# Optimization experiments

Hardware: AMD Instinct MI355X
Metric: run time of the kernel (lower is better)

## Reference

```python
import jax, jax.numpy as jnp
from jax import lax

D_MODEL = 1024
BATCH = 8
SEQ = 2048
DEPTH = 1
DEC_BATCH = 128
DEC_SEQ = 8

M_HEADS = 4
M_HEAD_DIM = D_MODEL // M_HEADS
M_WIDTH = M_HEADS * M_HEAD_DIM
CONV_W = 4
G_HEADS = 4
G_DK = D_MODEL // (2 * G_HEADS)
G_DV = D_MODEL // G_HEADS
G_KW = G_HEADS * G_DK
G_VW = G_HEADS * G_DV
G_RANK = 16
G_TAU = 16.0
D_FF = 2816
CHUNK = 64
EPS = 1e-6


IN_SPLITS = (M_WIDTH, M_WIDTH, M_WIDTH, 2 * M_HEADS, G_KW, G_KW, G_VW, G_VW, G_RANK, D_MODEL, D_MODEL)
IN_WIDTH = 3 * M_WIDTH + 2 * M_HEADS + 2 * G_KW + 2 * G_VW + G_RANK + 2 * D_MODEL


def _rmsnorm(x, g):
    xf = x.astype(jnp.float32)
    y = xf * lax.rsqrt(jnp.mean(xf * xf, axis=-1, keepdims=True) + EPS)
    return (y * g.astype(jnp.float32)).astype(x.dtype)


def _head_norm(h, g, dtype):
    y = h * lax.rsqrt(jnp.mean(h * h, axis=-1, keepdims=True) + EPS)
    B, H, T, d = h.shape
    y = y.transpose(0, 2, 1, 3).reshape(B, T, H * d)
    return (y * g.astype(jnp.float32)).astype(dtype)


def _swiglu(h, w_up, w_down):
    a, g = jnp.split(h @ w_up, 2, axis=-1)
    return (jax.nn.silu(g) * a) @ w_down


def _causal_conv(u, buf, w, b):
    full = jnp.concatenate([buf.astype(u.dtype), u], axis=1)
    T = u.shape[1]
    y = b
    for j in range(CONV_W):
        y = y + full[:, j:j + T] * w[j]
    return y, full[:, full.shape[1] - (CONV_W - 1):]


def _chunk_len(T):
    return CHUNK if T % CHUNK == 0 else T


def _to_chunks(a, L):
    B, H, T = a.shape[:3]
    a = a.reshape(B, H, T // L, L, *a.shape[3:])
    return jnp.moveaxis(a, 2, 0)


def _mlstm_scan(q, k, v, ig, lf, C0, n0, m0):
    B, H, T, d = q.shape
    L = _chunk_len(T)
    xs = tuple(_to_chunks(a, L) for a in (q, k, v, ig, lf))
    causal = jnp.tril(jnp.ones((L, L), dtype=bool))

    def step(carry, inp):
        C, n, m = carry
        qb, kb, vb, ib, fb = inp
        b = jnp.cumsum(fb, axis=-1)
        m_t = b + jnp.maximum(m[..., None], lax.cummax(ib - b, axis=2))
        inter = jnp.exp(b + m[..., None] - m_t)
        logD = b[..., :, None] - b[..., None, :] + ib[..., None, :] - m_t[..., :, None]
        Dm = jnp.exp(jnp.where(causal, logD, -jnp.inf))
        s = jnp.einsum('bhtd,bhsd->bhts', qb, kb) * Dm
        num = inter[..., None] * jnp.einsum('bhtd,bhed->bhte', qb, C) + jnp.einsum('bhts,bhse->bhte', s, vb)
        den = inter * jnp.einsum('bhtd,bhd->bht', qb, n) + jnp.sum(s, axis=-1)
        h = num / jnp.maximum(jnp.abs(den), jnp.exp(-m_t))[..., None]
        m_L = m_t[..., -1]
        w = jnp.exp(b[..., -1:] - b + ib - m_L[..., None])
        decay = jnp.exp(b[..., -1] + m - m_L)
        C_new = decay[..., None, None] * C + jnp.einsum('bhs,bhse,bhsd->bhed', w, vb, kb)
        n_new = decay[..., None] * n + jnp.einsum('bhs,bhsd->bhd', w, kb)
        return (C_new, n_new, m_L), h

    (C, n, m), hc = lax.scan(step, (C0, n0, m0), xs)
    h = jnp.moveaxis(hc, 0, 2).reshape(B, H, T, d)
    return h, C, n, m


def _gla_scan(q, k, v, la, S0):
    B, H, T, _ = q.shape
    dv = v.shape[-1]
    L = _chunk_len(T)
    xs = tuple(_to_chunks(a, L) for a in (q, k, v, la))
    causal = jnp.tril(jnp.ones((L, L), dtype=bool))[:, :, None]

    def step(S, inp):
        qb, kb, vb, ab = inp
        A = jnp.cumsum(ab, axis=2)
        inter = jnp.einsum('bhtd,bhde->bhte', qb * jnp.exp(A), S)
        diff = jnp.where(causal, A[:, :, :, None, :] - A[:, :, None, :, :], -jnp.inf)
        att = jnp.einsum('bhtd,bhtsd,bhsd->bhts', qb, jnp.exp(diff), kb)
        o = inter + jnp.einsum('bhts,bhse->bhte', att, vb)
        A_L = A[:, :, -1]
        S_new = jnp.exp(A_L)[..., None] * S + jnp.einsum('bhsd,bhse->bhde', kb * jnp.exp(A_L[:, :, None] - A), vb)
        return S_new, o

    S, oc = lax.scan(step, S0, xs)
    o = jnp.moveaxis(oc, 0, 2).reshape(B, H, T, dv)
    return o, S


def _mixer(h, conv_buf, C0, n0, m0, S0, W, l):
    B, T, _ = h.shape
    dt = h.dtype
    f32 = jnp.float32
    proj = h @ W['w_in'][l]
    idx, acc = [], 0
    for wdt in IN_SPLITS[:-1]:
        acc += wdt
        idx.append(acc)
    u_m, v_m, o_m, if_m, q_g, k_g, v_g, r_g, a_g, g_a, g_b = jnp.split(proj, idx, axis=-1)

    c, conv_new = _causal_conv(u_m, conv_buf, W['conv_w'][l], W['conv_b'][l])
    ch = jax.nn.silu(c).reshape(B, T, M_HEADS, M_HEAD_DIM)
    q = jnp.einsum('bthd,hde->bhte', ch, W['w_mq'][l]).astype(f32)
    k = (jnp.einsum('bthd,hde->bhte', ch, W['w_mk'][l]) * (M_HEAD_DIM ** -0.5)).astype(f32)
    v = v_m.reshape(B, T, M_HEADS, M_HEAD_DIM).transpose(0, 2, 1, 3).astype(f32)
    gates = (if_m.reshape(B, T, 2, M_HEADS) + W['b_if'][l]).astype(f32)
    ig = gates[:, :, 0].transpose(0, 2, 1)
    lf = jax.nn.log_sigmoid(gates[:, :, 1]).transpose(0, 2, 1)
    hm, C, n, m = _mlstm_scan(q, k, v, ig, lf, C0.astype(f32), n0.astype(f32), m0.astype(f32))
    hm = jax.nn.sigmoid(o_m) * _head_norm(hm, W['g_mhead'][l], dt)

    qg = (q_g.reshape(B, T, G_HEADS, G_DK).transpose(0, 2, 1, 3) * (G_DK ** -0.5)).astype(f32)
    kg = k_g.reshape(B, T, G_HEADS, G_DK).transpose(0, 2, 1, 3).astype(f32)
    vg = v_g.reshape(B, T, G_HEADS, G_DV).transpose(0, 2, 1, 3).astype(f32)
    la = jax.nn.log_sigmoid((a_g @ W['w_a2'][l] + W['b_a'][l]).astype(f32)) / G_TAU
    la = la.reshape(B, T, G_HEADS, G_DK).transpose(0, 2, 1, 3)
    og, S = _gla_scan(qg, kg, vg, la, S0.astype(f32))
    og = jax.nn.silu(r_g) * _head_norm(og, W['g_ghead'][l], dt)

    y = jax.nn.sigmoid(g_a) * (hm @ W['w_pa'][l]) + jax.nn.sigmoid(g_b) * (og @ W['w_pb'][l])
    out = y @ W['w_o'][l]
    return out, conv_new.astype(dt), C.astype(dt), n.astype(dt), m.astype(dt), S.astype(dt)


def _trunk(x, st_conv, st_C, st_n, st_m, st_S, W):
    convs, Cs, ns, ms, Ss = [], [], [], [], []
    for l in range(DEPTH):
        x = x + 0.5 * _swiglu(_rmsnorm(x, W['g_ffn1'][l]), W['w_ffn1_up'][l], W['w_ffn1_down'][l])
        mix, cv, C, n, m, S = _mixer(_rmsnorm(x, W['g_mix'][l]), st_conv[l], st_C[l], st_n[l], st_m[l], st_S[l], W, l)
        x = x + mix
        x = x + 0.5 * _swiglu(_rmsnorm(x, W['g_ffn2'][l]), W['w_ffn2_up'][l], W['w_ffn2_down'][l])
        convs.append(cv); Cs.append(C); ns.append(n); ms.append(m); Ss.append(S)
    y = _rmsnorm(x, W['g_final'])
    return y, jnp.stack(convs), jnp.stack(Cs), jnp.stack(ns), jnp.stack(ms), jnp.stack(Ss)


def setup_inputs(seed: int = 0) -> dict:
    key = jax.random.key(seed)
    ks = iter(jax.random.split(key, 40))
    nrm = lambda shape, s: jax.random.normal(next(ks), shape, jnp.float32) * s
    gain = lambda shape: 1.0 + nrm(shape, 0.05)
    f_bias = jnp.linspace(3.0, 6.0, M_HEADS, dtype=jnp.float32)
    b_if = jnp.stack([nrm((DEPTH, M_HEADS), 0.1), f_bias + nrm((DEPTH, M_HEADS), 0.1)], axis=1)
    return {
        "x_prompt": nrm((BATCH, SEQ, D_MODEL), 1.0),
        "x_sample": nrm((DEC_BATCH, DEC_SEQ, D_MODEL), 1.0),
        "state_conv": nrm((DEPTH, DEC_BATCH, CONV_W - 1, M_WIDTH), 1.0),
        "state_mlstm_C": nrm((DEPTH, DEC_BATCH, M_HEADS, M_HEAD_DIM, M_HEAD_DIM), 0.1),
        "state_mlstm_n": nrm((DEPTH, DEC_BATCH, M_HEADS, M_HEAD_DIM), 0.1),
        "state_mlstm_m": nrm((DEPTH, DEC_BATCH, M_HEADS), 1.0),
        "state_gla_S": nrm((DEPTH, DEC_BATCH, G_HEADS, G_DK, G_DV), 0.1),
        "g_ffn1": gain((DEPTH, D_MODEL)),
        "w_ffn1_up": nrm((DEPTH, D_MODEL, 2 * D_FF), D_MODEL ** -0.5),
        "w_ffn1_down": nrm((DEPTH, D_FF, D_MODEL), D_FF ** -0.5),
        "g_mix": gain((DEPTH, D_MODEL)),
        "w_in": nrm((DEPTH, D_MODEL, IN_WIDTH), D_MODEL ** -0.5),
        "conv_w": nrm((DEPTH, CONV_W, M_WIDTH), CONV_W ** -0.5),
        "conv_b": nrm((DEPTH, M_WIDTH), 0.02),
        "w_mq": nrm((DEPTH, M_HEADS, M_HEAD_DIM, M_HEAD_DIM), M_HEAD_DIM ** -0.5),
        "w_mk": nrm((DEPTH, M_HEADS, M_HEAD_DIM, M_HEAD_DIM), M_HEAD_DIM ** -0.5),
        "b_if": b_if,
        "g_mhead": gain((DEPTH, M_WIDTH)),
        "w_a2": nrm((DEPTH, G_RANK, G_KW), G_RANK ** -0.5),
        "b_a": nrm((DEPTH, G_KW), 0.1),
        "g_ghead": gain((DEPTH, G_VW)),
        "w_pa": nrm((DEPTH, M_WIDTH, D_MODEL), M_WIDTH ** -0.5),
        "w_pb": nrm((DEPTH, G_VW, D_MODEL), G_VW ** -0.5),
        "w_o": nrm((DEPTH, D_MODEL, D_MODEL), D_MODEL ** -0.5),
        "g_ffn2": gain((DEPTH, D_MODEL)),
        "w_ffn2_up": nrm((DEPTH, D_MODEL, 2 * D_FF), D_MODEL ** -0.5),
        "w_ffn2_down": nrm((DEPTH, D_FF, D_MODEL), D_FF ** -0.5),
        "g_final": gain((D_MODEL,)),
    }


def reference(x_prompt, x_sample, state_conv, state_mlstm_C, state_mlstm_n, state_mlstm_m, state_gla_S,
              g_ffn1, w_ffn1_up, w_ffn1_down, g_mix, w_in, conv_w, conv_b, w_mq, w_mk, b_if, g_mhead,
              w_a2, b_a, g_ghead, w_pa, w_pb, w_o, g_ffn2, w_ffn2_up, w_ffn2_down, g_final):
    W = {
        'g_ffn1': g_ffn1, 'w_ffn1_up': w_ffn1_up, 'w_ffn1_down': w_ffn1_down, 'g_mix': g_mix,
        'w_in': w_in, 'conv_w': conv_w, 'conv_b': conv_b, 'w_mq': w_mq, 'w_mk': w_mk, 'b_if': b_if,
        'g_mhead': g_mhead, 'w_a2': w_a2, 'b_a': b_a, 'g_ghead': g_ghead, 'w_pa': w_pa, 'w_pb': w_pb,
        'w_o': w_o, 'g_ffn2': g_ffn2, 'w_ffn2_up': w_ffn2_up, 'w_ffn2_down': w_ffn2_down, 'g_final': g_final,
    }
    B = x_prompt.shape[0]
    dt = x_prompt.dtype
    z_conv = jnp.zeros((DEPTH, B, CONV_W - 1, M_WIDTH), dt)
    z_C = jnp.zeros((DEPTH, B, M_HEADS, M_HEAD_DIM, M_HEAD_DIM), dt)
    z_n = jnp.zeros((DEPTH, B, M_HEADS, M_HEAD_DIM), dt)
    z_m = jnp.zeros((DEPTH, B, M_HEADS), dt)
    z_S = jnp.zeros((DEPTH, B, G_HEADS, G_DK, G_DV), dt)
    y_prompt, conv_p, C_p, n_p, m_p, S_p = _trunk(x_prompt, z_conv, z_C, z_n, z_m, z_S, W)
    y_sample, conv_s, C_s, n_s, m_s, S_s = _trunk(x_sample, state_conv, state_mlstm_C, state_mlstm_n,
                                                  state_mlstm_m, state_gla_S, W)
    return (y_prompt, y_sample, conv_p, C_p, n_p, m_p, S_p, conv_s, C_s, n_s, m_s, S_s)
```

## Files before the change

kernel.hip:

```cpp
#include <hip/hip_runtime.h>
#include <cstdio>
#include <cstdint>
#include <hip/hip_cooperative_groups.h>
namespace cg = cooperative_groups;
namespace mk {
#define LAS __attribute__((address_space(3)))
#define GAS __attribute__((address_space(1)))
typedef unsigned short bf16_t;
typedef short bf16x8 __attribute__((ext_vector_type(8)));
typedef float f32x4 __attribute__((ext_vector_type(4)));
typedef float f32x2 __attribute__((ext_vector_type(2)));
typedef unsigned u32x4 __attribute__((ext_vector_type(4)));
typedef unsigned u32x2 __attribute__((ext_vector_type(2)));

constexpr int D = 1024, FF = 2816, T_P = 16384, T_S = 1024, T = T_P + T_S, SEQ = 2048, NB = 8, DEC_B = 128, DEC_T = 8;
constexpr int NH = 4, HD = 256, GDK = 128, GDV = 256, GKW = 512, INW = 8216;
constexpr int NWAVES = 8, NTHR = 512;
constexpr float EPS = 1e-6f;
constexpr int NCH_P = T_P / 64;
constexpr int NGRP = T / 64;

__device__ __forceinline__ unsigned f2bf(float f) { unsigned u = __builtin_bit_cast(unsigned, f); return (u + 0x7fffu + ((u >> 16) & 1u)) >> 16; }
__device__ __forceinline__ unsigned pk2(float lo, float hi) { return f2bf(lo) | (f2bf(hi) << 16); }
__device__ __forceinline__ float bf2f(unsigned short b) { return __builtin_bit_cast(float, (unsigned)b << 16); }
// ... 118 lines not shown
#define PG8_ABASE(u) ((const char*)((u).seg ? g.A1 : g.A0) + ((size_t)(u).z * g.zA) * 2 + (size_t)(u).pm * 2 * hstepA)
#define PG8_BBASE(u) ((const char*)((u).seg ? g.B1 : g.B0) + ((size_t)(u).z * g.zB) * 2 + (size_t)(u).pn * 2 * hstepB)
    Unit cur, nxt; int ui = 0;
    if (!S.next(0, cur)) return;
    f32x4 acc[2][2][4][2];
#pragma unroll
    for (int a = 0; a < 2; ++a)
#pragma unroll
        for (int b = 0; b < 2; ++b)
#pragma unroll
            for (int m = 0; m < 4; ++m)
#pragma unroll
                for (int n = 0; n < 2; ++n) acc[a][b][m][n] = (f32x4){0.f, 0.f, 0.f, 0.f};
    bf16x8 At[4][2], B0[2][2], B1[2][2];
    const char* cA = PG8_ABASE(cur); const char* cB = PG8_BBASE(cur);
    PG8_STAGE(PG8_SB(0, 0), cB, voffB); PG8_STAGE(PG8_SB(0, 1), cB + hstepB, voffB); PG8_STAGE(PG8_SA(0, 0), cA, voffA); PG8_STAGE(PG8_SA(0, 1), cA + hstepA, voffA);
    if (wr == 1) PG8_BAR;
    PG8_WAIT_V(2); PG8_BAR;
    PG8_STAGE(PG8_SB(1, 0), cB + kstep, voffB); PG8_STAGE(PG8_SA(1, 0), cA + kstep, voffA); PG8_STAGE(PG8_SB(1, 1), cB + hstepB + kstep, voffB);
    PG8_WAIT_V(6); PG8_BAR;
    for (;;) {
        const bool has_next = S.next(ui + 1, nxt);
        const char* nA = has_next ? PG8_ABASE(nxt) : cA; const char* nB = has_next ? PG8_BBASE(nxt) : cB;
        for (int t = 0; t < nt; t += 2) {
            const bool last = (t == nt - 2);
            const char* a1 = cA + (size_t)(t + 1) * kstep;
            const char* a2 = last ? nA : cA + (size_t)(t + 2) * kstep; const char* b2 = last ? nB : cB + (size_t)(t + 2) * kstep;
            const char* a3 = a2 + kstep; const char* b3 = b2 + kstep;
            PG8_LDB(B0, 0, 0); PG8_LDB(B1, 0, 1); PG8_SCHED; PG8_LDA(At, 0, 0); PG8_STAGE(PG8_SA(1, 1), a1 + hstepA, voffA);
            PG8_WAIT_V(8); PG8_WAIT_L(0); PG8_BAR; PG8_MMA(0, 0, At, B0); PG8_MMA(0, 1, At, B1); PG8_BAR; PG8_SCHED;
            PG8_LDA(At, 0, 1); PG8_STAGE(PG8_SB(0, 0), b2, voffB); PG8_STAGE(PG8_SB(0, 1), b2 + hstepB, voffB); PG8_STAGE(PG8_SA(0, 0), a2, voffA);
            PG8_WAIT_V(8); PG8_WAIT_L(0); PG8_BAR; PG8_MMA(1, 0, At, B0); PG8_MMA(1, 1, At, B1); PG8_BAR; PG8_SCHED;
            PG8_LDB(B0, 1, 0); PG8_LDB(B1, 1, 1); PG8_SCHED; PG8_LDA(At, 1, 0); PG8_STAGE(PG8_SA(0, 1), a2 + hstepA, voffA);
            PG8_WAIT_V(8); PG8_WAIT_L(0); PG8_BAR; PG8_MMA(0, 0, At, B0); PG8_MMA(0, 1, At, B1); PG8_BAR; PG8_SCHED;
            PG8_LDA(At, 1, 1); PG8_STAGE(PG8_SB(1, 0), b3, voffB); PG8_STAGE(PG8_SB(1, 1), b3 + hstepB, voffB); PG8_STAGE(PG8_SA(1, 0), a3, voffA);
            PG8_WAIT_V(8); PG8_WAIT_L(0); PG8_BAR; PG8_MMA(1, 0, At, B0); PG8_MMA(1, 1, At, B1); PG8_BAR; PG8_SCHED;
        }
        if (wr == 0) PG8_BAR;
        if constexpr (Epi::NEEDS_RS) {
            if (tid < 256) { const float* q_ = E.SSQ + (size_t)((cur.seg ? cur.pn : cur.pm) * 256 + tid) * 16; const f32x4 a_ = *(const f32x4*)q_, b_ = *(const f32x4*)(q_ + 4), c_ = *(const f32x4*)(q_ + 8), d_ = *(const f32x4*)(q_ + 12);
                const float s_ = ((a_.x + a_.y) + (a_.z + a_.w)) + ((b_.x + b_.y) + (b_.z + b_.w)) + ((c_.x + c_.y) + (c_.z + c_.w)) + ((d_.x + d_.y) + (d_.z + d_.w));
                ((LAS float*)(lds + STAGE_BYTES))[tid] = 1.f / sqrtf(s_ * (1.f / 1024.f) + 1e-6f); }
            PG8_WAIT_L(0); PG8_BAR; asm volatile("" ::: "memory");
        }
        E(acc, cur, wr, wc, fr, fq, (const LAS float*)(lds + STAGE_BYTES));
        if (!has_next) break;
#pragma unroll
        for (int a = 0; a < 2; ++a)
#pragma unroll
            for (int b = 0; b < 2; ++b)
#pragma unroll
                for (int m = 0; m < 4; ++m)
#pragma unroll
                    for (int n = 0; n < 2; ++n) acc[a][b][m][n] = (f32x4){0.f, 0.f, 0.f, 0.f};
        cur = nxt; cA = nA; cB = nB; ++ui;
        if (wr == 1) PG8_BAR;
    }
    PG8_WAIT_V(0);
    PG8_BAR;
// ... 21 lines not shown
constexpr size_t W_UP2 = W_O + (size_t)D * D * 2, W_DN2 = W_UP2 + (size_t)2 * FF * D * 2, W_END = W_DN2 + (size_t)D * FF * 2;
static_assert(W_END <= 61 * MiB, "weights");
constexpr size_t WS_XBF = 61 * MiB;
constexpr size_t WS_MISC = WS_XBF + SZ_TD2;
constexpr size_t M_SSQ = WS_MISC;
constexpr size_t M_GATES = M_SSQ + (size_t)T * 16 * 4;
constexpr size_t M_SC = M_GATES + (size_t)T * 32 * 4;
constexpr size_t M_EAL = M_SC + (size_t)5 * NH * T * 4;
constexpr size_t M_DEN = M_EAL + (size_t)384 * GKW * 4;
constexpr size_t M_END = M_DEN + (size_t)T * 4 * 4;
static_assert(M_END <= WS_MISC + 6 * MiB, "misc");
constexpr size_t WS_ACT = WS_MISC + 6 * MiB;
constexpr size_t A_Q = WS_ACT, A_K = A_Q + SZ_TD2, A_QT = A_K + SZ_TD2;
constexpr size_t WS_SIG = WS_ACT + 94 * MiB;
constexpr size_t S_SIGO = WS_SIG, S_SILUR = S_SIGO + SZ_TD2, S_SIGA = S_SILUR + SZ_TD2, S_SIGB = S_SIGA + SZ_TD2;
constexpr size_t WS_VT = WS_SIG + 4 * SZ_TD2;
constexpr size_t WS_KT = WS_VT + 2 * SZ_TD2;
constexpr size_t WS_G = WS_KT + SZ_TD2;
constexpr size_t G_KT = WS_G, G_KTT = WS_G + SZ_TD2 / 2;
constexpr size_t WS_HN = WS_G + SZ_TD2;
constexpr size_t WS_END = WS_HN + SZ_TD2;
static_assert(A_QT + SZ_TD2 / 2 <= WS_SIG && WS_END <= 502 * MiB, "ws map");
constexpr size_t O_YP = 0, O_YS = 16777216, O_CONVP = 17825792, O_CP = 17850368, O_NP = 19947520, O_MP = 19955712, O_SP = 19955744, O_CONVS = 21004320, O_CS = 21397536, O_NS = 54951968, O_MS = 55083040, O_SS = 55083552, O_END = 71860768;
constexpr size_t DO_U = O_CS * 4, DO_QG = DO_U + SZ_TD2, DO_KG = DO_QG + SZ_TD2 / 2, DO_CH = DO_KG + SZ_TD2 / 2;
static_assert(DO_CH + SZ_TD2 <= O_NS * 4, "d_out temporaries");

struct P {
    const float* in[28]; float* out; unsigned char* ws;
};
#define WSP(T_, off) ((T_*)(p.ws + (off)))
#define DOP(T_, off) ((T_*)((unsigned char*)p.out + (off)))

__device__ __forceinline__ int win_src(int n) {
    if (n < 1024) return n;
    if (n < 2048) return 2048 + (n - 1024);
    if (n < 2560) return 3080 + (n - 2048);
    if (n < 3072) return 3592 + (n - 2560);
    if (n < 4096) return 5128 + (n - 3072);
    if (n < 5120) return 6168 + (n - 4096);
    if (n < 6144) return 7192 + (n - 5120);
    if (n < 6400) { const int j = n - 6144; return j < 8 ? 3072 + j : (j < 24 ? 6152 + (j - 8) : -1); }
    if (n < 7424) return 1024 + (n - 6400);
    return 4104 + (n - 7424);
}
__device__ __forceinline__ int up_src(int n) { const int t = n >> 8, r = n & 255; return (r >> 7) * FF + t * 128 + (r & 127); }
template <int MAP>
// ... 51 lines not shown
    }
}
__device__ __forceinline__ float row_rs(const float* SSQ, int row) {
    const f32x4* q = (const f32x4*)(SSQ + (size_t)row * 16); const f32x4 a = q[0], b = q[1], c = q[2], d = q[3];
    const float s = ((a.x + a.y) + (a.z + a.w)) + ((b.x + b.y) + (b.z + b.w)) + ((c.x + c.y) + (c.z + c.w)) + ((d.x + d.y) + (d.z + d.w));
    return 1.f / sqrtf(s * (1.f / D) + EPS);
}

typedef pg8::Unit Unit;
#define EPI_ARGS const f32x4 (&acc)[2][2][4][2], const Unit& u, int wr, int wc, int fr, int fq, const LAS float* rst
struct EpiUp { static constexpr bool NEEDS_RS = true; const float* SSQ; bf16_t* ACT;
    __device__ __forceinline__ void operator()(EPI_ARGS) const {
        const int row0 = u.pm * 256 + wr * 64 + fr, col0 = u.pn * 128 + wc * 32 + 8 * fq;
#pragma unroll
        for (int ai = 0; ai < 2; ++ai)
#pragma unroll
            for (int m = 0; m < 4; ++m) { const int row = row0 + ai * 128 + m * 16; const float rs = rst[wr * 64 + fr + ai * 128 + m * 16]; u32x4 w; unsigned* wp = (unsigned*)&w;
#pragma unroll
                for (int n = 0; n < 2; ++n) { const f32x4 a = acc[ai][0][m][n] * rs, g = acc[ai][1][m][n] * rs;
                    wp[2 * n] = pk2(silu_(g[0]) * a[0], silu_(g[1]) * a[1]); wp[2 * n + 1] = pk2(silu_(g[2]) * a[2], silu_(g[3]) * a[3]); }
                *(u32x4*)(ACT + (size_t)row * FF + col0) = w; }
    }
};
template <bool WB> struct EpiRes { static constexpr bool NEEDS_RS = false; const float* xi_p; const float* xi_s; float* xo; bf16_t* XBo; float* SSQ; float alpha;
    __device__ __forceinline__ void operator()(EPI_ARGS) const {
        const int row0 = u.pm * 256 + wr * 64 + fr; const float* xi = u.pm < T_P / 256 ? xi_p : xi_s;
#pragma unroll
        for (int ai = 0; ai < 2; ++ai)
#pragma unroll
            for (int m = 0; m < 4; ++m) { const int row = row0 + ai * 128 + m * 16; float ss = 0.f;
#pragma unroll
                for (int bj = 0; bj < 2; ++bj) { const int col = u.pn * 256 + bj * 128 + wc * 32 + 8 * fq; const size_t off = (size_t)row * D + col;
                    const f32x4 x0 = *(const f32x4*)(xi + off), x1 = *(const f32x4*)(xi + off + 4);
                    const f32x4 y0 = x0 + acc[ai][bj][m][0] * alpha, y1 = x1 + acc[ai][bj][m][1] * alpha;
                    *(f32x4*)(xo + off) = y0; *(f32x4*)(xo + off + 4) = y1;
                    ss += (y0[0] * y0[0] + y0[1] * y0[1]) + (y0[2] * y0[2] + y0[3] * y0[3]) + (y1[0] * y1[0] + y1[1] * y1[1]) + (y1[2] * y1[2] + y1[3] * y1[3]);
                    if (WB) { u32x4 w; w.x = pk2(y0[0], y0[1]); w.y = pk2(y0[2], y0[3]); w.z = pk2(y1[0], y1[1]); w.w = pk2(y1[2], y1[3]); *(u32x4*)(XBo + off) = w; } }
                ss += __shfl_xor(ss, 16); ss += __shfl_xor(ss, 32);
                if (fq == 0) SSQ[(size_t)row * 16 + u.pn * 4 + wc] = ss; }
    }
};
struct EpiIn { static constexpr bool NEEDS_RS = true; const float* SSQ; bf16_t *U, *SIGO, *QG, *KG, *SILUR, *SIGA, *SIGB, *VT; float* GATES;
    __device__ __forceinline__ void operator()(EPI_ARGS) const {
        if (u.seg == 0) {
            const int row0 = u.pm * 256 + wr * 64 + fr; const int pn = u.pn;
            bf16_t* dst; int ld, cb, act;
            if (pn < 4) { dst = U; ld = D; cb = pn * 256; act = 0; } else if (pn < 8) { dst = SIGO; ld = D; cb = (pn - 4) * 256; act = 1; }
            else if (pn < 10) { dst = QG; ld = GKW; cb = (pn - 8) * 256; act = 0; } else if (pn < 12) { dst = KG; ld = GKW; cb = (pn - 10) * 256; act = 0; }
            else if (pn < 16) { dst = SILUR; ld = D; cb = (pn - 12) * 256; act = 2; } else if (pn < 20) { dst = SIGA; ld = D; cb = (pn - 16) * 256; act = 1; }
            else { dst = SIGB; ld = D; cb = (pn - 20) * 256; act = 1; }
#pragma unroll
            for (int ai = 0; ai < 2; ++ai)
#pragma unroll
                for (int m = 0; m < 4; ++m) { const int row = row0 + ai * 128 + m * 16; const float rs = rst[wr * 64 + fr + ai * 128 + m * 16];
                    if (pn == 24) { if (wc == 0) { *(f32x4*)(GATES + (size_t)row * 32 + 8 * fq) = acc[ai][0][m][0] * rs; *(f32x4*)(GATES + (size_t)row * 32 + 8 * fq + 4) = acc[ai][0][m][1] * rs; } continue; }
#pragma unroll
                    for (int bj = 0; bj < 2; ++bj) { f32x4 v0 = acc[ai][bj][m][0] * rs, v1 = acc[ai][bj][m][1] * rs;
                        if (act == 1) { for (int i = 0; i < 4; ++i) { v0[i] = sigmoid_(v0[i]); v1[i] = sigmoid_(v1[i]); } }
                        else if (act == 2) { for (int i = 0; i < 4; ++i) { v0[i] = silu_(v0[i]); v1[i] = silu_(v1[i]); } }
                        u32x4 w; w.x = pk2(v0[0], v0[1]); w.y = pk2(v0[2], v0[3]); w.z = pk2(v1[0], v1[1]); w.w = pk2(v1[2], v1[3]);
                        *(u32x4*)(dst + (size_t)row * ld + cb + bj * 128 + wc * 32 + 8 * fq) = w; } }
        } else {
// ... 150 lines not shown
    }
}

#define MFMA16(a, b, c) __builtin_amdgcn_mfma_f32_16x16x32_bf16(a, b, c, 0, 0, 0)
#define LBAR() do { asm volatile("s_waitcnt lgkmcnt(0)" ::: "memory"); __builtin_amdgcn_s_barrier(); asm volatile("" ::: "memory"); } while (0)
template <bool ML>
__device__ __forceinline__ void scan_prompt(const P& p, LAS unsigned char* lds, int b, int h, int es) {
    constexpr int DK = ML ? 256 : 128, ES = ML ? 64 : 128, NE = ML ? 80 : 128, NET = NE / 16, NDT = DK / 128  , KS = DK / 32;
    constexpr int QS = DK * 2 + 16, VS = 144;
    constexpr int OFF_Q = 0, OFF_K = OFF_Q + 64 * QS, OFF_V = OFF_K + 64 * QS, OFF_S = OFF_V + NE * VS, OFF_C = OFF_S + 64 * VS, OFF_SC = OFF_C + NE * QS;
    static_assert(OFF_SC + 1280 <= 140 * 1024, "scan LDS");
    constexpr int NT = NET * 4, TPW = (NT + 7) / 8;
    constexpr int QPT = 64 * (DK / 8) / NTHR, VPT = ES * 8 / NTHR;
    int tid_ = threadIdx.x; asm volatile("" : "+v"(tid_));
    const int tid = tid_, w = __builtin_amdgcn_readfirstlane(tid >> 6), lane = tid & 63, fr = lane & 15, fq = lane >> 4;
    const size_t row0 = (size_t)b * SEQ;
    const bf16_t* Qg = ML ? WSP(const bf16_t, A_Q) + row0 * D + h * 256 : WSP(const bf16_t, A_QT) + row0 * GKW + h * 128;
    const bf16_t* Kg = ML ? WSP(const bf16_t, A_K) + row0 * D + h * 256 : WSP(const bf16_t, G_KT) + row0 * GKW + h * 128;
    constexpr int LDQ = ML ? D : GKW;
    const bf16_t* VTg = WSP(const bf16_t, WS_VT) + (size_t)((ML ? 0 : 1024) + h * 256 + es * ES) * T + row0;
    const bf16_t* KTg = (ML ? WSP(const bf16_t, WS_KT) + (size_t)(h * 256) * T : WSP(const bf16_t, G_KTT) + (size_t)(h * 128) * T) + row0;
    const float* SC = WSP(const float, M_SC) + (size_t)h * T + row0;
    const float* EALg = WSP(const float, M_EAL) + (size_t)(b * 32) * GKW + h * 128;
    bf16_t* OUT = ML ? WSP(bf16_t, WS_HN) : WSP(bf16_t, WS_XBF);
    LAS float* scal = (LAS float*)(lds + OFF_SC);
    for (int i = tid; i < NE * QS / 4; i += NTHR) ((LAS unsigned*)(lds + OFF_C))[i] = 0u;
    if (ML) for (int i = tid; i < 16 * VS / 4; i += NTHR) ((LAS unsigned*)(lds + OFF_V + ES * VS))[i] = (i < VS / 4) ? 0x3f803f80u : 0u;
    f32x4 accC[NDT][NET];
#pragma unroll
    for (int a = 0; a < NDT; ++a)
#pragma unroll
        for (int e = 0; e < NET; ++e) accC[a][e] = (f32x4){0.f, 0.f, 0.f, 0.f};
    u32x4 sq[QPT], sk[QPT], sv[VPT]; float ssc = 0.f;
#define STAGE_LOAD(c_) do { const size_t r0_ = (size_t)(c_) * 64; \
        _Pragma("unroll") for (int j = 0; j < QPT; ++j) { const int i = tid + NTHR * j, rr = i / (DK / 8), cc = i % (DK / 8); sq[j] = *(const u32x4*)(Qg + (r0_ + rr) * LDQ + cc * 8); sk[j] = *(const u32x4*)(Kg + (r0_ + rr) * LDQ + cc * 8); } \
        _Pragma("unroll") for (int j = 0; j < VPT; ++j) { const int i = tid + NTHR * j, rr = i >> 3, cc = i & 7; sv[j] = *(const u32x4*)(VTg + (size_t)rr * T + r0_ + cc * 8); } \
        if (ML) { if (tid < 320) ssc = SC[(size_t)((tid >> 6) == 3 ? 4 : ((tid >> 6) == 4 ? 3 : (tid >> 6))) * SC_STRIDE + r0_ + (tid & 63)]; } else if (tid < 128) ssc = EALg[(size_t)(c_) * GKW + tid]; } while (0)
#define STAGE_WRITE() do { \
        _Pragma("unroll") for (int j = 0; j < QPT; ++j) { const int i = tid + NTHR * j, rr = i / (DK / 8), cc = i % (DK / 8); *(LAS u32x4*)(lds + OFF_Q + rr * QS + cc * 16) = sq[j]; *(LAS u32x4*)(lds + OFF_K + rr * QS + cc * 16) = sk[j]; } \
        _Pragma("unroll") for (int j = 0; j < VPT; ++j) { const int i = tid + NTHR * j, rr = i >> 3, cc = i & 7; *(LAS u32x4*)(lds + OFF_V + rr * VS + cc * 16) = sv[j]; } \
        if (tid < (ML ? 320 : 128)) scal[tid] = ssc; } while (0)
    STAGE_LOAD(0); STAGE_WRITE(); LBAR();
    for (int c = 0; c < 32; ++c) {
        const size_t r0 = (size_t)c * 64;
        if (c + 1 < 32) STAGE_LOAD(c + 1);
        bf16x8 kt[NDT][2];
#pragma unroll
// ... 150 lines not shown
        vf[0 * 256 + tid] = bflo(vw.x); vf[1 * 256 + tid] = bfhi(vw.x); vf[2 * 256 + tid] = bflo(vw.y); vf[3 * 256 + tid] = bfhi(vw.y); vf[4 * 256 + tid] = bflo(vw.z); vf[5 * 256 + tid] = bfhi(vw.z); vf[6 * 256 + tid] = bflo(vw.w); vf[7 * 256 + tid] = bfhi(vw.w); }
    else if (tid < 384) eal[tid - 256] = WSP(const float, M_EAL)[(size_t)(256 + seq) * GKW + h * 128 + (tid - 256)];
    SBAR();
    if (tid < 64) { const int t = tid >> 3, s = tid & 7; float dot = 0.f; for (int d = 0; d < 128; ++d) dot += qf[t * 128 + d] * kf[s * 128 + d]; att[tid] = (s <= t) ? dot : 0.f; }
    const int e4 = 4 * lane;
    f32x4 vr[8], ai[8];
#pragma unroll
    for (int s = 0; s < 8; ++s) { vr[s] = *(const LAS f32x4*)(vf + s * 256 + e4); ai[s] = (f32x4){0.f, 0.f, 0.f, 0.f}; }
    const float* S0 = p.in[6] + sh * GDK * GDV; float* Sn = p.out + O_SS + sh * GDK * GDV;
#pragma unroll 4
    for (int dd = 0; dd < 16; ++dd) { const int d = 16 * w + dd;
        const f32x4 s0 = *(const f32x4*)(S0 + (size_t)d * GDV + e4); f32x4 up = s0;
#pragma unroll
        for (int s = 0; s < 8; ++s) { up += vr[s] * kf[s * 128 + d]; ai[s] += s0 * qf[s * 128 + d]; }
        *(f32x4*)(Sn + (size_t)d * GDV + e4) = up * eal[d]; }
#pragma unroll
    for (int t = 0; t < 8; ++t) *(LAS f32x4*)(part + (size_t)(w * 8 + t) * 256 + e4) = ai[t];
    SBAR();
    { const int t = tid >> 6; f32x4 o = {0.f, 0.f, 0.f, 0.f};
#pragma unroll
      for (int ww = 0; ww < 8; ++ww) o += *(const LAS f32x4*)(part + (size_t)(ww * 8 + t) * 256 + e4);
#pragma unroll
      for (int s = 0; s < 8; ++s) o += *(const LAS f32x4*)(vf + s * 256 + e4) * att[t * 8 + s];
      u32x2 wv; wv.x = pk2(o[0], o[1]); wv.y = pk2(o[2], o[3]); *(u32x2*)(WSP(bf16_t, WS_XBF) + (R0 + t) * D + h * 256 + e4) = wv; }
    SBAR();
}
#ifndef MK_SCAN_PARTS
#define MK_SCAN_PARTS 3
#endif
__device__ __forceinline__ void p5_scan(const P& p, LAS unsigned char* lds, int bid, int G, unsigned* counter, int parts) {
    if (parts & 1) for (int it = bid; it < 192; it += G) {
        if (it < 128) scan_prompt<true>(p, lds, it >> 4, (it >> 2) & 3, it & 3);
        else { const int i = it - 128; scan_prompt<false>(p, lds, i >> 3, (i >> 1) & 3, i & 1); }
    }
    LAS int* slot = (LAS int*)(lds + 140 * 1024);
    if (parts & 2) for (;;) {
        if (threadIdx.x == 0) *slot = (int)atomicAdd(counter, 1u);
        SBAR();
        const int it = *slot;
        SBAR();
        if (it >= 1024) break;
        if (it < 512) sample_ml(p, lds, it >> 2, it & 3); else sample_gla(p, lds, (it - 512) >> 2, it & 3);
    }
}
__device__ __forceinline__ void p5b_norm(const P& p, int gw, int NGW, int lane) {
    const bf16_t* HN = WSP(const bf16_t, WS_HN); const bf16_t* OG = WSP(const bf16_t, WS_XBF); const bf16_t* SIGO = WSP(const bf16_t, S_SIGO); const bf16_t* SILUR = WSP(const bf16_t, S_SILUR);
    bf16_t* HM = WSP(bf16_t, A_Q); bf16_t* OGN = WSP(bf16_t, A_K); const float* DEN = WSP(const float, M_DEN);
    const int h = lane >> 4, c0 = h * 256 + (lane & 15) * 16;
    float gm[16], gg[16];
#pragma unroll
    for (int i = 0; i < 16; ++i) { gm[i] = p.in[17][c0 + i]; gg[i] = p.in[20][c0 + i]; }
#pragma unroll 2
    for (int row = gw; row < T; row += NGW) {
#pragma unroll
        for (int br = 0; br < 2; ++br) {
            const bf16_t* src = (br == 0 ? HN : OG) + (size_t)row * D + c0; const bf16_t* gsrc = (br == 0 ? SIGO : SILUR) + (size_t)row * D + c0;
            const u32x4 a = *(const u32x4*)src, b = *(const u32x4*)(src + 8), ga = *(const u32x4*)gsrc, gb = *(const u32x4*)(gsrc + 8);
            float v[16] = {bflo(a.x), bfhi(a.x), bflo(a.y), bfhi(a.y), bflo(a.z), bfhi(a.z), bflo(a.w), bfhi(a.w), bflo(b.x), bfhi(b.x), bflo(b.y), bfhi(b.y), bflo(b.z), bfhi(b.z), bflo(b.w), bfhi(b.w)};
            float gt[16] = {bflo(ga.x), bfhi(ga.x), bflo(ga.y), bfhi(ga.y), bflo(ga.z), bfhi(ga.z), bflo(ga.w), bfhi(ga.w), bflo(gb.x), bfhi(gb.x), bflo(gb.y), bfhi(gb.y), bflo(gb.z), bfhi(gb.z), bflo(gb.w), bfhi(gb.w)};
            float ss = 0.f;
#pragma unroll
            for (int i = 0; i < 16; ++i) ss += v[i] * v[i];
            ss += __shfl_xor(ss, 1); ss += __shfl_xor(ss, 2); ss += __shfl_xor(ss, 4); ss += __shfl_xor(ss, 8);
            float extra = EPS; if (br == 0) { const float dn = DEN[(size_t)row * 4 + h]; extra = EPS * dn * dn; }
            const float sc = 1.f / sqrtf(ss * (1.f / 256.f) + extra);
            unsigned o[8];
#pragma unroll
            for (int i = 0; i < 8; ++i) { const float g0 = br == 0 ? gm[2 * i] : gg[2 * i], g1 = br == 0 ? gm[2 * i + 1] : gg[2 * i + 1]; o[i] = pk2(gt[2 * i] * g0 * v[2 * i] * sc, gt[2 * i + 1] * g1 * v[2 * i + 1] * sc); }
            bf16_t* dst = (br == 0 ? HM : OGN) + (size_t)row * D + c0;
// ... 30 lines not shown
#endif
__global__ void __launch_bounds__(NTHR, 2) mk_fwd(P p) {
    cg::grid_group grid = cg::this_grid();
    extern __shared__ __attribute__((aligned(16))) unsigned char lds_raw[];
    LAS unsigned char* lds = (LAS unsigned char*)lds_raw;
    const int bid = blockIdx.x, G = gridDim.x, NGW = G * NWAVES; const size_t gsz = (size_t)G * NTHR;
    if (threadIdx.x < 4) ((LAS unsigned*)(lds + 140 * 1024 + 16))[threadIdx.x] = 0u;
    __syncthreads();
    const XcdBarrier xbar = xcd_barrier_post((unsigned*)(p.ws + WS_CTL) + CW_BAR, (volatile LAS unsigned*)(lds + 140 * 1024 + 16));
#define GRID_BAR() xcd_barrier(xbar)
#define TIDX() int tid = threadIdx.x; asm volatile("" : "+v"(tid)); const int lane = tid & 63, wave = __builtin_amdgcn_readfirstlane(tid >> 6), gw = bid * NWAVES + wave; const size_t gtid = (size_t)bid * NTHR + tid; (void)lane; (void)gw; (void)gtid
    float* SSQ = WSP(float, M_SSQ); float* XRES = p.out;
    bf16_t* XBF = WSP(bf16_t, WS_XBF); bf16_t* ACT = WSP(bf16_t, WS_ACT);
    constexpr int NM = T / 256;
#define PH(k) (MK_PH_LO <= (k) && (k) <= MK_PH_HI)
#define PHASE_BEGIN(k) _Pragma("nounroll") for (int rep_ = 0; rep_ <= ((MK_REP >> (k)) & 1); ++rep_) { if (rep_) GRID_BAR(); if (PH(k)) {
#define PHASE_END } }
    PHASE_BEGIN(0) TIDX(); p0_prologue(p, lds, gw, NGW, wave, lane); PHASE_END
    grid.sync();
    PHASE_BEGIN(1) pg8::Gemm g{XBF, WSP(bf16_t, W_UP1), nullptr, nullptr, D, D, D, 0, 0}; pg8::Sched S; S.init(NM, 2 * FF / 256, 1, 0, 0, 0, G, bid);
        EpiUp E{SSQ, ACT}; pg8::gemm_phase(lds, g, S, E); PHASE_END
    GRID_BAR();
    PHASE_BEGIN(2) pg8::Gemm g{ACT, WSP(bf16_t, W_DN1), nullptr, nullptr, FF, FF, FF, 0, 0}; pg8::Sched S; S.init(NM, D / 256, 1, 0, 0, 0, G, bid);
        EpiRes<true> E{p.in[0], p.in[1] - (size_t)T_P * D, XRES, XBF, SSQ, 0.5f}; pg8::gemm_phase(lds, g, S, E); PHASE_END
    GRID_BAR();
    PHASE_BEGIN(3) const bf16_t* Wi = WSP(bf16_t, W_IN); pg8::Gemm g{XBF, Wi, Wi + (size_t)6400 * D, XBF, D, D, D, 0, 0}; pg8::Sched S; S.init(NM, 25, 1, 8, NM, 1, G, bid);
        EpiIn E{SSQ, DOP(bf16_t, DO_U), WSP(bf16_t, S_SIGO), DOP(bf16_t, DO_QG), DOP(bf16_t, DO_KG), WSP(bf16_t, S_SILUR), WSP(bf16_t, S_SIGA), WSP(bf16_t, S_SIGB), WSP(bf16_t, WS_VT), WSP(float, M_GATES)};
        pg8::gemm_phase(lds, g, S, E); PHASE_END
    GRID_BAR();
    PHASE_BEGIN(4) TIDX(); p4_gates(p, lds, bid, tid); p4_gla(p, bid, G, tid); { const int ncb = G > 32 ? G - 16 : G; if (bid < ncb) p4_conv(p, gtid, (size_t)ncb * NTHR); } PHASE_END
    GRID_BAR();
    PHASE_BEGIN(5) const bf16_t* Wqk = WSP(bf16_t, W_QK); const bf16_t* CH = DOP(bf16_t, DO_CH); pg8::Gemm g{CH, Wqk, Wqk + (size_t)256 * D, CH, D, D, 256, 256, 256}; pg8::Sched S; S.init(NM, 2, 4, 1, NM, 4, G, bid);
        EpiQK E{WSP(bf16_t, A_Q), WSP(bf16_t, A_K), WSP(bf16_t, WS_KT)}; pg8::gemm_phase(lds, g, S, E); PHASE_END
    GRID_BAR();
    PHASE_BEGIN(6) p5_scan(p, lds, bid, G, (unsigned*)(p.ws + WS_CTL) + CW_CNT + rep_, rep_ ? MK_SCAN_PARTS : 3); PHASE_END
    GRID_BAR();
    PHASE_BEGIN(7) TIDX(); p5b_norm(p, gw, NGW, lane); PHASE_END
    GRID_BAR();
    PHASE_BEGIN(8) pg8::Sched S; S.init(NM, D / 256, 1, 0, 0, 0, G, bid); float* YT = WSP(float, WS_VT); bf16_t* Y = WSP(bf16_t, WS_KT);
        { pg8::Gemm g{WSP(bf16_t, A_Q), WSP(bf16_t, W_PA), nullptr, nullptr, D, D, D, 0, 0}; EpiMerge<0> E{WSP(bf16_t, S_SIGA), YT, Y}; pg8::gemm_phase(lds, g, S, E); }
        { pg8::Gemm g{WSP(bf16_t, A_K), WSP(bf16_t, W_PB), nullptr, nullptr, D, D, D, 0, 0}; EpiMerge<1> E{WSP(bf16_t, S_SIGB), YT, Y}; pg8::gemm_phase(lds, g, S, E); } PHASE_END
    GRID_BAR();
    PHASE_BEGIN(9) pg8::Gemm g{WSP(bf16_t, WS_KT), WSP(bf16_t, W_O), nullptr, nullptr, D, D, D, 0, 0}; pg8::Sched S; S.init(NM, D / 256, 1, 0, 0, 0, G, bid);
        EpiRes<true> E{XRES, XRES, XRES, XBF, SSQ, 1.0f}; pg8::gemm_phase(lds, g, S, E); PHASE_END
    GRID_BAR();
    PHASE_BEGIN(10) pg8::Gemm g{XBF, WSP(bf16_t, W_UP2), nullptr, nullptr, D, D, D, 0, 0}; pg8::Sched S; S.init(NM, 2 * FF / 256, 1, 0, 0, 0, G, bid);
        EpiUp E{SSQ, ACT}; pg8::gemm_phase(lds, g, S, E); PHASE_END
    GRID_BAR();
    PHASE_BEGIN(11) pg8::Gemm g{ACT, WSP(bf16_t, W_DN2), nullptr, nullptr, FF, FF, FF, 0, 0}; pg8::Sched S; S.init(NM, D / 256, 1, 0, 0, 0, G, bid);
        EpiRes<false> E{XRES, XRES, XRES, XBF, SSQ, 0.5f}; pg8::gemm_phase(lds, g, S, E); PHASE_END
    GRID_BAR();
#ifdef MK_EXTRA_SYNCS
    for (int i_ = 0; i_ < MK_EXTRA_SYNCS; ++i_) GRID_BAR();
#endif
    PHASE_BEGIN(12) TIDX(); p10_final(p, gw, NGW, lane); PHASE_END
#undef PH
#undef TIDX
#undef PHASE_BEGIN
#undef PHASE_END
#undef GRID_BAR
}
}

static int mk_launch(void* const* d_in, const int* in_sizes, int n_in, void* d_out, int out_size, void* d_ws, size_t ws_size, hipStream_t stream) {
    static int grid = 0;
    if (grid == 0) {
        if (n_in != 28 || (size_t)out_size != mk::O_END || ws_size < mk::WS_END) { fprintf(stderr, "kernel_launch: built for 28 inputs, %zu outputs, >= %zu bytes of workspace; got n_in %d, out %d, ws %zu; nothing launched\n", (size_t)mk::O_END, (size_t)mk::WS_END, n_in, out_size, ws_size); grid = -1; return -1; }
        int dev = 0, cus = 0, per_cu = 0;
        if (hipGetDevice(&dev) != hipSuccess || hipDeviceGetAttribute(&cus, hipDeviceAttributeMultiprocessorCount, dev) != hipSuccess) { grid = -1; return -1; }
        if (hipFuncSetAttribute((const void*)mk::mk_fwd, hipFuncAttributeMaxDynamicSharedMemorySize, mk::LDS_BYTES) != hipSuccess) { fprintf(stderr, "kernel_launch: hipFuncSetAttribute failed\n"); grid = -1; return -1; }
        if (hipOccupancyMaxActiveBlocksPerMultiprocessor(&per_cu, (const void*)mk::mk_fwd, mk::NTHR, mk::LDS_BYTES) != hipSuccess || per_cu < 1) { fprintf(stderr, "kernel_launch: occupancy query reports %d blocks per CU\n", per_cu); grid = -1; (void)hipGetLastError(); return -1; }
        grid = cus;
    }
// ... 12 lines not shown
```

Before: 1.887 ms.

## Carry residual stream in bf16 and drop fp32 residual writes in intermediate epilogues

```diff
diff --git a/kernel.hip b/kernel.hip
--- a/kernel.hip
+++ b/kernel.hip
@@ -164,10 +164,15 @@
     for (;;) {
         const bool has_next = S.next(ui + 1, nxt);
         const char* nA = has_next ? PG8_ABASE(nxt) : cA; const char* nB = has_next ? PG8_BBASE(nxt) : cB;
+#ifndef MK_KLOOP_PASSES
+#define MK_KLOOP_PASSES 1
+#endif
+        _Pragma("nounroll") for (int pass_ = 0; pass_ < MK_KLOOP_PASSES; ++pass_) {
+        const bool lastpass_ = pass_ == MK_KLOOP_PASSES - 1;
         for (int t = 0; t < nt; t += 2) {
             const bool last = (t == nt - 2);
             const char* a1 = cA + (size_t)(t + 1) * kstep;
-            const char* a2 = last ? nA : cA + (size_t)(t + 2) * kstep; const char* b2 = last ? nB : cB + (size_t)(t + 2) * kstep;
+            const char* a2 = last ? (lastpass_ ? nA : cA) : cA + (size_t)(t + 2) * kstep; const char* b2 = last ? (lastpass_ ? nB : cB) : cB + (size_t)(t + 2) * kstep;
             const char* a3 = a2 + kstep; const char* b3 = b2 + kstep;
             PG8_LDB(B0, 0, 0); PG8_LDB(B1, 0, 1); PG8_SCHED; PG8_LDA(At, 0, 0); PG8_STAGE(PG8_SA(1, 1), a1 + hstepA, voffA);
             PG8_WAIT_V(8); PG8_WAIT_L(0); PG8_BAR; PG8_MMA(0, 0, At, B0); PG8_MMA(0, 1, At, B1); PG8_BAR; PG8_SCHED;
@@ -177,6 +182,16 @@
             PG8_WAIT_V(8); PG8_WAIT_L(0); PG8_BAR; PG8_MMA(0, 0, At, B0); PG8_MMA(0, 1, At, B1); PG8_BAR; PG8_SCHED;
             PG8_LDA(At, 1, 1); PG8_STAGE(PG8_SB(1, 0), b3, voffB); PG8_STAGE(PG8_SB(1, 1), b3 + hstepB, voffB); PG8_STAGE(PG8_SA(1, 0), a3, voffA);
             PG8_WAIT_V(8); PG8_WAIT_L(0); PG8_BAR; PG8_MMA(1, 0, At, B0); PG8_MMA(1, 1, At, B1); PG8_BAR; PG8_SCHED;
+        }
+        if (!lastpass_) {
+#pragma unroll
+            for (int a = 0; a < 2; ++a)
+#pragma unroll
+                for (int b = 0; b < 2; ++b)
+#pragma unroll
+                    for (int m = 0; m < 4; ++m)
+#pragma unroll
+                        for (int n = 0; n < 2; ++n) acc[a][b][m][n] = (f32x4){0.f, 0.f, 0.f, 0.f}; }
         }
         if (wr == 0) PG8_BAR;
         if constexpr (Epi::NEEDS_RS) {
@@ -244,6 +259,7 @@
 constexpr size_t WS_END = WS_HN + SZ_TD2;
 static_assert(A_QT + SZ_TD2 / 2 <= WS_SIG && WS_END <= 502 * MiB, "ws map");
 constexpr size_t O_YP = 0, O_YS = 16777216, O_CONVP = 17825792, O_CP = 17850368, O_NP = 19947520, O_MP = 19955712, O_SP = 19955744, O_CONVS = 21004320, O_CS = 21397536, O_NS = 54951968, O_MS = 55083040, O_SS = 55083552, O_END = 71860768;
+constexpr size_t DO_OG = 0;
 constexpr size_t DO_U = O_CS * 4, DO_QG = DO_U + SZ_TD2, DO_KG = DO_QG + SZ_TD2 / 2, DO_CH = DO_KG + SZ_TD2 / 2;
 static_assert(DO_CH + SZ_TD2 <= O_NS * 4, "d_out temporaries");
 
@@ -341,22 +357,22 @@
                 *(u32x4*)(ACT + (size_t)row * FF + col0) = w; }
     }
 };
-template <bool WB> struct EpiRes { static constexpr bool NEEDS_RS = false; const float* xi_p; const float* xi_s; float* xo; bf16_t* XBo; float* SSQ; float alpha;
+template <int MODE> struct EpiRes { static constexpr bool NEEDS_RS = false; bf16_t* XB; float* XO; float* SSQ; float alpha;
     __device__ __forceinline__ void operator()(EPI_ARGS) const {
-        const int row0 = u.pm * 256 + wr * 64 + fr; const float* xi = u.pm < T_P / 256 ? xi_p : xi_s;
+        const int row0 = u.pm * 256 + wr * 64 + fr;
 #pragma unroll
         for (int ai = 0; ai < 2; ++ai)
 #pragma unroll
             for (int m = 0; m < 4; ++m) { const int row = row0 + ai * 128 + m * 16; float ss = 0.f;
 #pragma unroll
                 for (int bj = 0; bj < 2; ++bj) { const int col = u.pn * 256 + bj * 128 + wc * 32 + 8 * fq; const size_t off = (size_t)row * D + col;
-                    const f32x4 x0 = *(const f32x4*)(xi + off), x1 = *(const f32x4*)(xi + off + 4);
+                    const u32x4 xw = *(const u32x4*)(XB + off);
+                    const f32x4 x0 = {bflo(xw.x), bfhi(xw.x), bflo(xw.y), bfhi(xw.y)}, x1 = {bflo(xw.z), bfhi(xw.z), bflo(xw.w), bfhi(xw.w)};
                     const f32x4 y0 = x0 + acc[ai][bj][m][0] * alpha, y1 = x1 + acc[ai][bj][m][1] * alpha;
-                    *(f32x4*)(xo + off) = y0; *(f32x4*)(xo + off + 4) = y1;
-                    ss += (y0[0] * y0[0] + y0[1] * y0[1]) + (y0[2] * y0[2] + y0[3] * y0[3]) + (y1[0] * y1[0] + y1[1] * y1[1]) + (y1[2] * y1[2] + y1[3] * y1[3]);
-                    if (WB) { u32x4 w; w.x = pk2(y0[0], y0[1]); w.y = pk2(y0[2], y0[3]); w.z = pk2(y1[0], y1[1]); w.w = pk2(y1[2], y1[3]); *(u32x4*)(XBo + off) = w; } }
-                ss += __shfl_xor(ss, 16); ss += __shfl_xor(ss, 32);
-                if (fq == 0) SSQ[(size_t)row * 16 + u.pn * 4 + wc] = ss; }
+                    if (MODE == 0) { ss += (y0[0] * y0[0] + y0[1] * y0[1]) + (y0[2] * y0[2] + y0[3] * y0[3]) + (y1[0] * y1[0] + y1[1] * y1[1]) + (y1[2] * y1[2] + y1[3] * y1[3]);
+                        u32x4 w; w.x = pk2(y0[0], y0[1]); w.y = pk2(y0[2], y0[3]); w.z = pk2(y1[0], y1[1]); w.w = pk2(y1[2], y1[3]); *(u32x4*)(XB + off) = w; }
+                    else { *(f32x4*)(XO + off) = y0; *(f32x4*)(XO + off + 4) = y1; } }
+                if (MODE == 0) { ss += __shfl_xor(ss, 16); ss += __shfl_xor(ss, 32); if (fq == 0) SSQ[(size_t)row * 16 + u.pn * 4 + wc] = ss; } }
     }
 };
 struct EpiIn { static constexpr bool NEEDS_RS = true; const float* SSQ; bf16_t *U, *SIGO, *QG, *KG, *SILUR, *SIGA, *SIGB, *VT; float* GATES;
@@ -553,7 +569,7 @@
     const bf16_t* KTg = (ML ? WSP(const bf16_t, WS_KT) + (size_t)(h * 256) * T : WSP(const bf16_t, G_KTT) + (size_t)(h * 128) * T) + row0;
     const float* SC = WSP(const float, M_SC) + (size_t)h * T + row0;
     const float* EALg = WSP(const float, M_EAL) + (size_t)(b * 32) * GKW + h * 128;
-    bf16_t* OUT = ML ? WSP(bf16_t, WS_HN) : WSP(bf16_t, WS_XBF);
+    bf16_t* OUT = ML ? WSP(bf16_t, WS_HN) : DOP(bf16_t, DO_OG);
     LAS float* scal = (LAS float*)(lds + OFF_SC);
     for (int i = tid; i < NE * QS / 4; i += NTHR) ((LAS unsigned*)(lds + OFF_C))[i] = 0u;
     if (ML) for (int i = tid; i < 16 * VS / 4; i += NTHR) ((LAS unsigned*)(lds + OFF_V + ES * VS))[i] = (i < VS / 4) ? 0x3f803f80u : 0u;
@@ -750,7 +766,7 @@
       for (int ww = 0; ww < 8; ++ww) o += *(const LAS f32x4*)(part + (size_t)(ww * 8 + t) * 256 + e4);
 #pragma unroll
       for (int s = 0; s < 8; ++s) o += *(const LAS f32x4*)(vf + s * 256 + e4) * att[t * 8 + s];
-      u32x2 wv; wv.x = pk2(o[0], o[1]); wv.y = pk2(o[2], o[3]); *(u32x2*)(WSP(bf16_t, WS_XBF) + (R0 + t) * D + h * 256 + e4) = wv; }
+      u32x2 wv; wv.x = pk2(o[0], o[1]); wv.y = pk2(o[2], o[3]); *(u32x2*)(DOP(bf16_t, DO_OG) + (R0 + t) * D + h * 256 + e4) = wv; }
     SBAR();
 }
 #ifndef MK_SCAN_PARTS
@@ -772,7 +788,7 @@
     }
 }
 __device__ __forceinline__ void p5b_norm(const P& p, int gw, int NGW, int lane) {
-    const bf16_t* HN = WSP(const bf16_t, WS_HN); const bf16_t* OG = WSP(const bf16_t, WS_XBF); const bf16_t* SIGO = WSP(const bf16_t, S_SIGO); const bf16_t* SILUR = WSP(const bf16_t, S_SILUR);
+    const bf16_t* HN = WSP(const bf16_t, WS_HN); const bf16_t* OG = DOP(const bf16_t, DO_OG); const bf16_t* SIGO = WSP(const bf16_t, S_SIGO); const bf16_t* SILUR = WSP(const bf16_t, S_SILUR);
     bf16_t* HM = WSP(bf16_t, A_Q); bf16_t* OGN = WSP(bf16_t, A_K); const float* DEN = WSP(const float, M_DEN);
     const int h = lane >> 4, c0 = h * 256 + (lane & 15) * 16;
     float gm[16], gg[16];
@@ -849,7 +865,7 @@
         EpiUp E{SSQ, ACT}; pg8::gemm_phase(lds, g, S, E); PHASE_END
     GRID_BAR();
     PHASE_BEGIN(2) pg8::Gemm g{ACT, WSP(bf16_t, W_DN1), nullptr, nullptr, FF, FF, FF, 0, 0}; pg8::Sched S; S.init(NM, D / 256, 1, 0, 0, 0, G, bid);
-        EpiRes<true> E{p.in[0], p.in[1] - (size_t)T_P * D, XRES, XBF, SSQ, 0.5f}; pg8::gemm_phase(lds, g, S, E); PHASE_END
+        EpiRes<0> E{XBF, XRES, SSQ, 0.5f}; pg8::gemm_phase(lds, g, S, E); PHASE_END
     GRID_BAR();
     PHASE_BEGIN(3) const bf16_t* Wi = WSP(bf16_t, W_IN); pg8::Gemm g{XBF, Wi, Wi + (size_t)6400 * D, XBF, D, D, D, 0, 0}; pg8::Sched S; S.init(NM, 25, 1, 8, NM, 1, G, bid);
         EpiIn E{SSQ, DOP(bf16_t, DO_U), WSP(bf16_t, S_SIGO), DOP(bf16_t, DO_QG), DOP(bf16_t, DO_KG), WSP(bf16_t, S_SILUR), WSP(bf16_t, S_SIGA), WSP(bf16_t, S_SIGB), WSP(bf16_t, WS_VT), WSP(float, M_GATES)};
@@ -869,13 +885,13 @@
         { pg8::Gemm g{WSP(bf16_t, A_K), WSP(bf16_t, W_PB), nullptr, nullptr, D, D, D, 0, 0}; EpiMerge<1> E{WSP(bf16_t, S_SIGB), YT, Y}; pg8::gemm_phase(lds, g, S, E); } PHASE_END
     GRID_BAR();
     PHASE_BEGIN(9) pg8::Gemm g{WSP(bf16_t, WS_KT), WSP(bf16_t, W_O), nullptr, nullptr, D, D, D, 0, 0}; pg8::Sched S; S.init(NM, D / 256, 1, 0, 0, 0, G, bid);
-        EpiRes<true> E{XRES, XRES, XRES, XBF, SSQ, 1.0f}; pg8::gemm_phase(lds, g, S, E); PHASE_END
+        EpiRes<0> E{XBF, XRES, SSQ, 1.0f}; pg8::gemm_phase(lds, g, S, E); PHASE_END
     GRID_BAR();
     PHASE_BEGIN(10) pg8::Gemm g{XBF, WSP(bf16_t, W_UP2), nullptr, nullptr, D, D, D, 0, 0}; pg8::Sched S; S.init(NM, 2 * FF / 256, 1, 0, 0, 0, G, bid);
         EpiUp E{SSQ, ACT}; pg8::gemm_phase(lds, g, S, E); PHASE_END
     GRID_BAR();
     PHASE_BEGIN(11) pg8::Gemm g{ACT, WSP(bf16_t, W_DN2), nullptr, nullptr, FF, FF, FF, 0, 0}; pg8::Sched S; S.init(NM, D / 256, 1, 0, 0, 0, G, bid);
-        EpiRes<false> E{XRES, XRES, XRES, XBF, SSQ, 0.5f}; pg8::gemm_phase(lds, g, S, E); PHASE_END
+        EpiRes<1> E{XBF, XRES, SSQ, 0.5f}; pg8::gemm_phase(lds, g, S, E); PHASE_END
     GRID_BAR();
 #ifdef MK_EXTRA_SYNCS
     for (int i_ = 0; i_ < MK_EXTRA_SYNCS; ++i_) GRID_BAR();
```

New measurement: 1.787 ms. 5.3% less time.
